# Kernel optimization log

Measured on AMD Instinct MI355X. Metric: run time of the kernel, lower is better.

Reference implementation:

```python
"""Hybrid decoder residual block (1 layer), causal.

Sub-layer 1 (token mixing): parallel branches on the same normalised, adaLN-modulated input.
  branch A: multi-scale retention (RetNet), chunkwise-recurrent form.
  branch B: dilated sliding-window softmax attention (LongNet mixture of dilations) with rotary,
            head groups (128,1), (512,4), (2048,16), groups combined by softmax denominators.
  One combined input projection feeds all head groups of both mixers; each branch is projected
  to D_MODEL, merged with per-channel sigmoid gates (one per branch), then one output projection.
Sub-layer 2 (channel mixing): gated MLP with a causal depthwise conv (width 3) before the activation.
Every sub-layer: RMSNorm -> adaLN shift/scale -> sub-layer -> RMSNorm -> adaLN gate -> residual add.

Inputs: x (BATCH, SEQ, D_MODEL) f32, c (BATCH, D_MODEL) f32, positions (BATCH, SEQ) int32,
        learned parameters stacked with a leading DEPTH axis.
Output: (BATCH, SEQ, D_MODEL).
"""
import jax, jax.numpy as jnp
from jax import lax
import numpy as np

D_MODEL = 2048
BATCH = 4
SEQ = 8192
DEPTH = 1

RET_HEADS = 8
RET_QK_DIM = 256
RET_V_DIM = 512
RET_CHUNK = 128
ATT_GROUPS = ((128, 1), (512, 4), (2048, 16))
ATT_HEADS_PER_GROUP = 6
ATT_HEAD_DIM = 128
ATT_BLOCK = 128
ROPE_THETA = 10000.0
D_FF = 5632
CONV_WIDTH = 3
NORM_EPS = 1e-6

N_ATT_GROUPS = len(ATT_GROUPS)
RET_QK_W = RET_HEADS * RET_QK_DIM
RET_V_W = RET_HEADS * RET_V_DIM
ATT_HEADS = N_ATT_GROUPS * ATT_HEADS_PER_GROUP
ATT_W = ATT_HEADS * ATT_HEAD_DIM
IN_PROJ_SIZES = (RET_QK_W, RET_QK_W, RET_V_W, RET_V_W, ATT_W, ATT_W, ATT_W)
IN_PROJ_W = sum(IN_PROJ_SIZES)
N_BRANCHES = 2


def rms_norm(x, gain):
    xf = x.astype(jnp.float32)
    y = xf * lax.rsqrt(jnp.mean(xf * xf, axis=-1, keepdims=True) + NORM_EPS)
    return (y * gain.astype(jnp.float32)).astype(x.dtype)


def modulate(h, shift, scale):
    return h * (1.0 + scale[:, None, :]) + shift[:, None, :]


def rotary(t, positions):
    d = t.shape[-1]
    inv_freq = ROPE_THETA ** (-jnp.arange(0, d, 2, dtype=jnp.float32) / d)
    ang = positions.astype(jnp.float32)[:, :, None] * inv_freq
    cos = jnp.cos(ang)[:, :, None, :]
    sin = jnp.sin(ang)[:, :, None, :]
    tf = t.astype(jnp.float32)
    t1, t2 = tf[..., : d // 2], tf[..., d // 2:]
    out = jnp.concatenate([t1 * cos - t2 * sin, t2 * cos + t1 * sin], axis=-1)
    return out.astype(t.dtype)


def in_projection(h, w_in):
    proj = h @ w_in
    return jnp.split(proj, list(np.cumsum(IN_PROJ_SIZES)[:-1]), axis=-1)


def retention_chunkwise(q, k, v):
    """Multi-scale retention, chunkwise recurrent form.
    q, k: (B, S, H, dk) (already rotated), v: (B, S, H, dv) -> (B, S, H, dv) float32."""
    B, S, H, dk = q.shape
    dv = v.shape[-1]
    C = RET_CHUNK
    N = S // C
    qf = q.astype(jnp.float32)
    kf = k.astype(jnp.float32) * (dk ** -0.5)
    vf = v.astype(jnp.float32)
    log_gamma = jnp.log1p(-jnp.exp2(-5.0 - jnp.arange(H, dtype=jnp.float32)))
    idx = jnp.arange(C, dtype=jnp.float32)
    dist = idx[:, None] - idx[None, :]
    decay_mat = jnp.where(dist[None] >= 0,
                          jnp.exp(jnp.maximum(dist, 0.0)[None] * log_gamma[:, None, None]), 0.0)
    xi = jnp.exp((idx[None, :] + 1.0) * log_gamma[:, None])
    zeta = jnp.exp((C - 1.0 - idx[None, :]) * log_gamma[:, None])
    gamma_c = jnp.exp(C * log_gamma)

    def to_chunks(t):
        return t.reshape(B, N, C, H, t.shape[-1]).transpose(1, 0, 3, 2, 4)

    def step(state, inp):
        qc, kc, vc = inp
        scores = jnp.einsum('bhid,bhjd->bhij', qc, kc) * decay_mat
        inner = jnp.einsum('bhij,bhjv->bhiv', scores, vc)
        cross = jnp.einsum('bhid,bhdv->bhiv', qc, state) * xi[None, :, :, None]
        new_state = state * gamma_c[None, :, None, None] + jnp.einsum(
            'bhjd,bhjv->bhdv', kc, vc * zeta[None, :, :, None])
        return new_state, inner + cross

    state0 = jnp.zeros((B, H, dk, dv), jnp.float32)
    _, out = lax.scan(step, state0, (to_chunks(qf), to_chunks(kf), to_chunks(vf)))
    return out.transpose(1, 0, 3, 2, 4).reshape(B, S, H, dv)


def dilated_window_attention(q, k, v, window, dilation):
    """Causal dilated sliding-window attention for one head group.
    Query t attends to t, t-r, t-2r, ..., t-window (r = dilation). Keys are gathered by stride:
    the sequence is split into r stride classes, in which the pattern is a contiguous causal band
    of span window/r, swept in blocks of ATT_BLOCK queries against the current and previous block.
    q, k, v: (B, S, H, dh). Returns out (B, S, H, dh) and log softmax denominator (B, S, H)."""
    B, S, H, dh = q.shape
    span = window // dilation
    L = ATT_BLOCK
    assert span <= L
    n = S // dilation
    nb = -(-n // L)
    n_pad = nb * L

    def to_classes(t):
        t = t.reshape(B, n, dilation, H, dh).transpose(0, 2, 3, 1, 4)
        t = jnp.pad(t, ((0, 0), (0, 0), (0, 0), (0, n_pad - n), (0, 0)))
        return t.reshape(B, dilation, H, nb, L, dh)

    def with_prev_block(t):
        prev = jnp.pad(t[:, :, :, :-1], ((0, 0), (0, 0), (0, 0), (1, 0), (0, 0), (0, 0)))
        return jnp.concatenate([prev, t], axis=4)

    qb = to_classes(q)
    kw = with_prev_block(to_classes(k))
    vw = with_prev_block(to_classes(v))
    s = jnp.einsum('brhnqd,brhnkd->brhnqk', qb, kw).astype(jnp.float32) * (dh ** -0.5)
    iq = jnp.arange(L)[:, None]
    ik = jnp.arange(2 * L)[None, :]
    blk = jnp.arange(nb)[:, None, None]
    dist = L + iq - ik
    kpos = blk * L - L + ik
    valid = (dist >= 0) & (dist <= span) & (kpos >= 0)
    s = jnp.where(valid, s, -jnp.inf)
    m = jnp.max(s, axis=-1, keepdims=True)
    p = jnp.exp(s - m)
    denom = jnp.sum(p, axis=-1, keepdims=True)
    o = jnp.einsum('brhnqk,brhnkd->brhnqd', p, vw.astype(jnp.float32)) / denom
    lse = (m + jnp.log(denom))[..., 0]
    o = o.reshape(B, dilation, H, n_pad, dh)[:, :, :, :n].transpose(0, 3, 1, 2, 4).reshape(B, S, H, dh)
    lse = lse.reshape(B, dilation, H, n_pad)[..., :n].transpose(0, 3, 1, 2).reshape(B, S, H)
    return o.astype(q.dtype), lse


def hybrid_mixer(h, positions, w_in, ret_norm_gain, w_ret_out, w_att_out,
                 w_branch_gate, b_branch_gate, w_mix_out):
    B, S, _ = h.shape
    rq, rk, rv, rg, aq, ak, av = in_projection(h, w_in)

    rq = rotary(rq.reshape(B, S, RET_HEADS, RET_QK_DIM), positions)
    rk = rotary(rk.reshape(B, S, RET_HEADS, RET_QK_DIM), positions)
    rv = rv.reshape(B, S, RET_HEADS, RET_V_DIM)
    ret = retention_chunkwise(rq, rk, rv)
    ret = ret * lax.rsqrt(jnp.mean(ret * ret, axis=-1, keepdims=True) + NORM_EPS)
    ret = (ret * ret_norm_gain.astype(jnp.float32)).astype(h.dtype).reshape(B, S, RET_V_W)
    y_ret = (jax.nn.silu(rg) * ret) @ w_ret_out

    aq = rotary(aq.reshape(B, S, ATT_HEADS, ATT_HEAD_DIM), positions)
    ak = rotary(ak.reshape(B, S, ATT_HEADS, ATT_HEAD_DIM), positions)
    av = av.reshape(B, S, ATT_HEADS, ATT_HEAD_DIM)
    outs, lses = [], []
    for g, (window, dilation) in enumerate(ATT_GROUPS):
        sl = slice(g * ATT_HEADS_PER_GROUP, (g + 1) * ATT_HEADS_PER_GROUP)
        o, lse = dilated_window_attention(aq[:, :, sl], ak[:, :, sl], av[:, :, sl], window, dilation)
        outs.append(o)
        lses.append(lse)
    alpha = jax.nn.softmax(jnp.stack(lses, axis=0), axis=0)
    att = jnp.concatenate([outs[g] * alpha[g][..., None].astype(h.dtype) for g in range(N_ATT_GROUPS)],
                          axis=2).reshape(B, S, ATT_W)
    y_att = att @ w_att_out

    gates = jax.nn.sigmoid(h @ w_branch_gate + b_branch_gate)
    g_ret, g_att = jnp.split(gates, N_BRANCHES, axis=-1)
    return (g_ret * y_ret + g_att * y_att) @ w_mix_out


def conv_ffn(h, w_ffn_up, conv_w, conv_b, w_ffn_down):
    S = h.shape[1]
    up = h @ w_ffn_up
    a, b = jnp.split(up, 2, axis=-1)
    a_pad = jnp.pad(a, ((0, 0), (CONV_WIDTH - 1, 0), (0, 0)))
    a_conv = conv_b
    for j in range(CONV_WIDTH):
        start = CONV_WIDTH - 1 - j
        a_conv = a_conv + conv_w[j] * a_pad[:, start:start + S]
    return (jax.nn.gelu(a_conv, approximate=True) * b) @ w_ffn_down


def setup_inputs(seed: int = 0) -> dict:
    key = jax.random.key(seed)
    ks = jax.random.split(key, 20)
    f32 = jnp.float32

    def nrm(k, shape, fan_in, mult=1.0):
        return jax.random.normal(k, shape, f32) * (mult * fan_in ** -0.5)

    def gain(k, shape):
        return 1.0 + 0.05 * jax.random.normal(k, shape, f32)

    return {
        "x": jax.random.normal(ks[0], (BATCH, SEQ, D_MODEL), f32),
        "c": jax.random.normal(ks[1], (BATCH, D_MODEL), f32),
        "positions": jnp.broadcast_to(jnp.arange(SEQ, dtype=jnp.int32)[None, :], (BATCH, SEQ)),
        "w_ada": nrm(ks[2], (DEPTH, D_MODEL, 6 * D_MODEL), D_MODEL, 0.5),
        "b_ada": 0.01 * jax.random.normal(ks[3], (DEPTH, 6 * D_MODEL), f32),
        "g_pre_mix": gain(ks[4], (DEPTH, D_MODEL)),
        "w_in": nrm(ks[5], (DEPTH, D_MODEL, IN_PROJ_W), D_MODEL),
        "ret_norm_gain": gain(ks[6], (DEPTH, RET_HEADS, RET_V_DIM)),
        "w_ret_out": nrm(ks[7], (DEPTH, RET_V_W, D_MODEL), RET_V_W),
        "w_att_out": nrm(ks[8], (DEPTH, ATT_W, D_MODEL), ATT_W),
        "w_branch_gate": nrm(ks[9], (DEPTH, D_MODEL, N_BRANCHES * D_MODEL), D_MODEL),
        "b_branch_gate": 0.01 * jax.random.normal(ks[10], (DEPTH, N_BRANCHES * D_MODEL), f32),
        "w_mix_out": nrm(ks[11], (DEPTH, D_MODEL, D_MODEL), D_MODEL),
        "g_post_mix": gain(ks[12], (DEPTH, D_MODEL)),
        "g_pre_ffn": gain(ks[13], (DEPTH, D_MODEL)),
        "w_ffn_up": nrm(ks[14], (DEPTH, D_MODEL, 2 * D_FF), D_MODEL),
        "conv_w": nrm(ks[15], (DEPTH, CONV_WIDTH, D_FF), CONV_WIDTH),
        "conv_b": 0.01 * jax.random.normal(ks[16], (DEPTH, D_FF), f32),
        "w_ffn_down": nrm(ks[17], (DEPTH, D_FF, D_MODEL), D_FF),
        "g_post_ffn": gain(ks[18], (DEPTH, D_MODEL)),
    }


def reference(x, c, positions, w_ada, b_ada, g_pre_mix, w_in, ret_norm_gain, w_ret_out, w_att_out,
              w_branch_gate, b_branch_gate, w_mix_out, g_post_mix, g_pre_ffn, w_ffn_up, conv_w,
              conv_b, w_ffn_down, g_post_ffn):
    cond = jax.nn.silu(c)
    for l in range(DEPTH):
        ada = cond @ w_ada[l] + b_ada[l]
        sh_m, sc_m, gt_m, sh_f, sc_f, gt_f = jnp.split(ada, 6, axis=-1)
        h = modulate(rms_norm(x, g_pre_mix[l]), sh_m, sc_m)
        y = hybrid_mixer(h, positions, w_in[l], ret_norm_gain[l], w_ret_out[l], w_att_out[l],
                         w_branch_gate[l], b_branch_gate[l], w_mix_out[l])
        x = x + gt_m[:, None, :] * rms_norm(y, g_post_mix[l])
        h = modulate(rms_norm(x, g_pre_ffn[l]), sh_f, sc_f)
        y = conv_ffn(h, w_ffn_up[l], conv_w[l], conv_b[l], w_ffn_down[l])
        x = x + gt_f[:, None, :] * rms_norm(y, g_post_ffn[l])
    return x
```

## Files before the change

kernel.hip:

```cpp
#include <hip/hip_runtime.h>
#include <hip/hip_cooperative_groups.h>
#include <cstdio>
#include <cstdint>
namespace cg = cooperative_groups;

#define DI __device__ __forceinline__
#define LAS __attribute__((address_space(3)))
typedef unsigned short bf16_t;
typedef short bf16x8 __attribute__((ext_vector_type(8)));
typedef short s16x4 __attribute__((ext_vector_type(4)));
typedef float f32x4 __attribute__((ext_vector_type(4)));
typedef unsigned u32x4 __attribute__((ext_vector_type(4)));
typedef unsigned u32x2 __attribute__((ext_vector_type(2)));

#ifndef PHMASK
#define PHMASK 0xFFFF
#endif
#ifndef N_LAUNCH_PER_PHASE
#define N_LAUNCH_PER_PHASE 0
#endif

constexpr int T_TOK = 32768, DM = 2048, SEQ = 8192, NB = 4;
constexpr int FF = 5632;
constexpr int LDS_BYTES = 139264;
// ... 365 lines not shown
    return v - v * __builtin_amdgcn_rcpf(e + 1.0f);
}
struct EpiConvAct {
    const bf16_t* A; bf16_t* ACT; const float* conv_w; const float* conv_b;
    DI void operator()(const AccT& acc, const Unit& u, int wr, int wc, int fr, int fq) const {
        const int rowbase = u.pm * 256 + wr * 64 + fr;
#pragma unroll
        for (int bj = 0; bj < 2; ++bj) {
            const int col = u.pn * 256 + bj * 128 + wc * 32 + 8 * fq;
            f32x4 w0[2], w1[2], w2[2], cb[2];
#pragma unroll
            for (int hh = 0; hh < 2; ++hh) { w0[hh] = *(const f32x4*)(conv_w + col + 4 * hh); w1[hh] = *(const f32x4*)(conv_w + FF + col + 4 * hh); w2[hh] = *(const f32x4*)(conv_w + 2 * FF + col + 4 * hh); cb[hh] = *(const f32x4*)(conv_b + col + 4 * hh); }
#pragma unroll
            for (int aim = 0; aim < 4; ++aim) { const int ai = aim >> 1, mb = (aim & 1) * 2;
                u32x4 a0[4], a1[4], a2[4];
#pragma unroll
                for (int m = mb; m < mb + 2; ++m) {
                    const int row = rowbase + ai * 128 + m * 16; const int sq = row & (SEQ - 1);
                    const bf16_t* pa = A + (size_t)row * FF + col;
                    a0[m] = *(const u32x4*)pa;
                    a1[m] = *(const u32x4*)(pa - (sq >= 1 ? FF : 0));
                    a2[m] = *(const u32x4*)(pa - (sq >= 2 ? 2 * FF : 0));
                }
#pragma unroll
                for (int m = mb; m < mb + 2; ++m) {
                    const int row = rowbase + ai * 128 + m * 16; const int sq = row & (SEQ - 1);
                    const float k1 = sq >= 1 ? 1.0f : 0.0f, k2 = sq >= 2 ? 1.0f : 0.0f;
                    const u32x4 x0 = a0[m], x1 = a1[m], x2 = a2[m];
                    const float f0[8] = {bflo(x0.x), bfhi(x0.x), bflo(x0.y), bfhi(x0.y), bflo(x0.z), bfhi(x0.z), bflo(x0.w), bfhi(x0.w)};
                    const float f1[8] = {bflo(x1.x), bfhi(x1.x), bflo(x1.y), bfhi(x1.y), bflo(x1.z), bfhi(x1.z), bflo(x1.w), bfhi(x1.w)};
                    const float f2[8] = {bflo(x2.x), bfhi(x2.x), bflo(x2.y), bfhi(x2.y), bflo(x2.z), bfhi(x2.z), bflo(x2.w), bfhi(x2.w)};
                    f32x4 o0, o1;
#pragma unroll
                    for (int j = 0; j < 4; ++j) {
                        const float c0 = cb[0][j] + w0[0][j] * f0[j] + k1 * (w1[0][j] * f1[j]) + k2 * (w2[0][j] * f2[j]);
                        const float c1 = cb[1][j] + w0[1][j] * f0[4 + j] + k1 * (w1[1][j] * f1[4 + j]) + k2 * (w2[1][j] * f2[4 + j]);
                        o0[j] = gelu_tanh(c0) * acc[ai][bj][m][0][j]; o1[j] = gelu_tanh(c1) * acc[ai][bj][m][1][j];
                    }
                    *(u32x4*)(ACT + (size_t)row * FF + col) = pack8(o0, o1);
                }
            }
        }
    }
};

DI int invperm32(int c) { return 16 * ((c >> 2) & 1) + 4 * (c >> 3) + (c & 3); }
DI int slot_std(int c) { return (c & ~31) | invperm32(c & 31); }
DI int slot_win(int c) {
    if (c >= 12288 && c < 16896) { const int tc = c & 255, hh = tc >> 7, bj = (tc >> 6) & 1, i64 = tc & 63, x = 64 * hh + i64; return (c & ~255) + 128 * bj + (x & ~31) + invperm32(x & 31); }
    return slot_std(c);
}
DI void transpose_item(const float* W, int K, int N, bf16_t* WT, int mode, LAS float* scr, int item, int lane) {
    const int nblk = N / 32, kb = item / nblk, nb = item % nblk, k0 = 64 * kb, n0 = 32 * nb;
#pragma unroll 8
    for (int i = 0; i < 32; ++i) { const int kk = 2 * i + (lane >> 5); scr[kk * 33 + (lane & 31)] = W[(size_t)(k0 + kk) * N + n0 + (lane & 31)]; }
    asm volatile("s_waitcnt lgkmcnt(0)" ::: "memory");
    const int c = lane & 7;
#pragma unroll
    for (int j = 0; j < 4; ++j) { const int n = (lane >> 3) + 8 * j; const LAS float* s = scr + (8 * c) * 33 + n;
        u32x4 o; o.x = cvt_pk_bf16(s[0 * 33], s[1 * 33]); o.y = cvt_pk_bf16(s[2 * 33], s[3 * 33]); o.z = cvt_pk_bf16(s[4 * 33], s[5 * 33]); o.w = cvt_pk_bf16(s[6 * 33], s[7 * 33]);
        const int drow = mode ? slot_win(n0 + n) : slot_std(n0 + n);
        *(u32x4*)(WT + (size_t)drow * K + k0 + 8 * c) = o; }
    asm volatile("s_waitcnt lgkmcnt(0)" ::: "memory");
}

DI void phase0(const Params& p, LAS unsigned char* lds) {
    const int tid = threadIdx.x, lane = tid & 63, wave = tid >> 6;
    LAS float* sc = (LAS float*)lds;
    LAS float* red = sc + 8192;
    float* ada = (float*)(p.ws + WS_ADA);
    for (int i = tid; i < 8192; i += 512) { const float v = p.c[i]; sc[i] = v / (1.0f + __expf(-v)); }
    __syncthreads();
    for (int cb = blockIdx.x; cb < 256; cb += gridDim.x) {
        if (lane < 48) {
            float a0 = 0.f, a1 = 0.f, a2 = 0.f, a3 = 0.f;
            const float* wp = p.w_ada + (size_t)(256 * wave) * 12288 + 48 * cb + lane;
#pragma unroll 8
            for (int k = 0; k < 256; ++k) { const float wv = wp[(size_t)k * 12288]; const int kk = 256 * wave + k;
                a0 += sc[kk] * wv; a1 += sc[2048 + kk] * wv; a2 += sc[4096 + kk] * wv; a3 += sc[6144 + kk] * wv; }
            red[(wave * 4 + 0) * 48 + lane] = a0; red[(wave * 4 + 1) * 48 + lane] = a1; red[(wave * 4 + 2) * 48 + lane] = a2; red[(wave * 4 + 3) * 48 + lane] = a3;
        }
        __syncthreads();
        if (tid < 192) { const int b = tid / 48, l = tid % 48; float s = 0.f;
#pragma unroll
            for (int w = 0; w < 8; ++w) s += red[(w * 4 + b) * 48 + l];
            ada[b * 12288 + 48 * cb + l] = s + p.b_ada[48 * cb + l]; }
        __syncthreads();
    }
    LAS float* scr = (LAS float*)(lds + 40960 + wave * 8448);
    const int gw = blockIdx.x * 8 + wave, NGW = gridDim.x * 8;
    constexpr int I_IN = (2048 / 64) * (19200 / 32), I_GATE = (2048 / 64) * (4096 / 32), I_RET = (4096 / 64) * (2048 / 32), I_ATT = (2304 / 64) * (2048 / 32),
                  I_MIX = (2048 / 64) * (2048 / 32), I_UP = (2048 / 64) * (11264 / 32), I_DOWN = (5632 / 64) * (2048 / 32);
    constexpr int NITEMS = I_IN + I_GATE + I_RET + I_ATT + I_MIX + I_UP + I_DOWN;
    for (int it = gw; it < NITEMS; it += NGW) {
        int r = it;
        if (r < I_IN) { transpose_item(p.w_in, 2048, 19200, (bf16_t*)(p.ws + WS_WIN), 1, scr, r, lane); continue; } r -= I_IN;
        if (r < I_GATE) { transpose_item(p.w_gate, 2048, 4096, (bf16_t*)(p.ws + WS_WGATE), 0, scr, r, lane); continue; } r -= I_GATE;
        if (r < I_RET) { transpose_item(p.w_ret_out, 4096, 2048, (bf16_t*)(p.ws + WS_WRET), 0, scr, r, lane); continue; } r -= I_RET;
        if (r < I_ATT) { transpose_item(p.w_att_out, 2304, 2048, (bf16_t*)(p.ws + WS_WATT), 0, scr, r, lane); continue; } r -= I_ATT;
        if (r < I_MIX) { transpose_item(p.w_mix, 2048, 2048, (bf16_t*)(p.ws + WS_WMIX), 0, scr, r, lane); continue; } r -= I_MIX;
        if (r < I_UP) { transpose_item(p.w_up, 2048, 11264, (bf16_t*)(p.ws + WS_WUP), 0, scr, r, lane); continue; } r -= I_UP;
        transpose_item(p.w_down, 5632, 2048, (bf16_t*)(p.ws + WS_WDOWN), 0, scr, r, lane);
    }
}

DI void phase_h(const Params& p) {
    const int lane = threadIdx.x & 63, wave = threadIdx.x >> 6;
    const float* ada = (const float*)(p.ws + WS_ADA); bf16_t* H = (bf16_t*)(p.ws + WS_H);
    for (int row = blockIdx.x * 8 + wave; row < T_TOK; row += gridDim.x * 8) {
        const float* xr = p.x + (size_t)row * DM; const int b = row / SEQ;
        f32x4 v[4][2]; float ss = 0.f;
#pragma unroll
        for (int it = 0; it < 4; ++it) { const int col = (it * 64 + lane) * 8; v[it][0] = *(const f32x4*)(xr + col); v[it][1] = *(const f32x4*)(xr + col + 4);
#pragma unroll
            for (int j = 0; j < 4; ++j) ss += v[it][0][j] * v[it][0][j] + v[it][1][j] * v[it][1][j]; }
        const float r = 1.0f / sqrtf(wave_sum(ss) * (1.0f / DM) + 1e-6f);
#pragma unroll
        for (int it = 0; it < 4; ++it) { const int col = (it * 64 + lane) * 8;
            f32x4 o[2];
#pragma unroll
            for (int hh = 0; hh < 2; ++hh) { const f32x4 g = *(const f32x4*)(p.g_pre_mix + col + 4 * hh), sh = *(const f32x4*)(ada + b * 12288 + col + 4 * hh), scl = *(const f32x4*)(ada + b * 12288 + 2048 + col + 4 * hh);
#pragma unroll
                for (int j = 0; j < 4; ++j) o[hh][j] = v[it][hh][j] * r * g[j] * (1.0f + scl[j]) + sh[j]; }
            *(u32x4*)(H + (size_t)row * DM + col) = pack8(o[0], o[1]); }
    }
}

DI void phase_postmix(const Params& p) {
    const int lane = threadIdx.x & 63, wave = threadIdx.x >> 6;
    const float* ada = (const float*)(p.ws + WS_ADA); const bf16_t* Y = (const bf16_t*)(p.ws + WS_Y); bf16_t* H2 = (bf16_t*)(p.ws + WS_H2);
    for (int row = blockIdx.x * 8 + wave; row < T_TOK; row += gridDim.x * 8) {
        const int b = row / SEQ; const float* ab = ada + b * 12288;
        f32x4 y[4][2]; float ss = 0.f;
#pragma unroll
        for (int it = 0; it < 4; ++it) { const int col = (it * 64 + lane) * 8; const u32x4 w = *(const u32x4*)(Y + (size_t)row * DM + col);
            y[it][0] = (f32x4){bflo(w.x), bfhi(w.x), bflo(w.y), bfhi(w.y)}; y[it][1] = (f32x4){bflo(w.z), bfhi(w.z), bflo(w.w), bfhi(w.w)};
#pragma unroll
            for (int j = 0; j < 4; ++j) ss += y[it][0][j] * y[it][0][j] + y[it][1][j] * y[it][1][j]; }
        const float ry = 1.0f / sqrtf(wave_sum(ss) * (1.0f / DM) + 1e-6f);
        float s1 = 0.f;
#pragma unroll
        for (int it = 0; it < 4; ++it) { const int col = (it * 64 + lane) * 8;
#pragma unroll
            for (int hh = 0; hh < 2; ++hh) { const f32x4 xv = *(const f32x4*)(p.x + (size_t)row * DM + col + 4 * hh), g = *(const f32x4*)(p.g_post_mix + col + 4 * hh), gt = *(const f32x4*)(ab + 4096 + col + 4 * hh);
                f32x4 o;
#pragma unroll
                for (int j = 0; j < 4; ++j) { o[j] = xv[j] + gt[j] * (y[it][hh][j] * ry * g[j]); s1 += o[j] * o[j]; }
                y[it][hh] = o; *(f32x4*)(p.out + (size_t)row * DM + col + 4 * hh) = o; } }
        const float r1 = 1.0f / sqrtf(wave_sum(s1) * (1.0f / DM) + 1e-6f);
#pragma unroll
        for (int it = 0; it < 4; ++it) { const int col = (it * 64 + lane) * 8; f32x4 o[2];
#pragma unroll
            for (int hh = 0; hh < 2; ++hh) { const f32x4 g = *(const f32x4*)(p.g_pre_ffn + col + 4 * hh), sh = *(const f32x4*)(ab + 6144 + col + 4 * hh), scl = *(const f32x4*)(ab + 8192 + col + 4 * hh);
#pragma unroll
                for (int j = 0; j < 4; ++j) o[hh][j] = y[it][hh][j] * r1 * g[j] * (1.0f + scl[j]) + sh[j]; }
            *(u32x4*)(H2 + (size_t)row * DM + col) = pack8(o[0], o[1]); }
    }
}

DI void phase_final(const Params& p) {
    const int lane = threadIdx.x & 63, wave = threadIdx.x >> 6;
    const float* ada = (const float*)(p.ws + WS_ADA); const bf16_t* Y = (const bf16_t*)(p.ws + WS_Y2);
    for (int row = blockIdx.x * 8 + wave; row < T_TOK; row += gridDim.x * 8) {
        const int b = row / SEQ; const float* ab = ada + b * 12288;
        f32x4 y[4][2]; float ss = 0.f;
#pragma unroll
        for (int it = 0; it < 4; ++it) { const int col = (it * 64 + lane) * 8; const u32x4 w = *(const u32x4*)(Y + (size_t)row * DM + col);
            y[it][0] = (f32x4){bflo(w.x), bfhi(w.x), bflo(w.y), bfhi(w.y)}; y[it][1] = (f32x4){bflo(w.z), bfhi(w.z), bflo(w.w), bfhi(w.w)};
#pragma unroll
            for (int j = 0; j < 4; ++j) ss += y[it][0][j] * y[it][0][j] + y[it][1][j] * y[it][1][j]; }
        const float ry = 1.0f / sqrtf(wave_sum(ss) * (1.0f / DM) + 1e-6f);
#pragma unroll
        for (int it = 0; it < 4; ++it) { const int col = (it * 64 + lane) * 8;
#pragma unroll
            for (int hh = 0; hh < 2; ++hh) { float* po = p.out + (size_t)row * DM + col + 4 * hh; const f32x4 xv = *(const f32x4*)po, g = *(const f32x4*)(p.g_post_ffn + col + 4 * hh), gt = *(const f32x4*)(ab + 10240 + col + 4 * hh);
                f32x4 o;
#pragma unroll
                for (int j = 0; j < 4; ++j) o[j] = xv[j] + gt[j] * (y[it][hh][j] * ry * g[j]);
                *(f32x4*)po = o; } }
    }
}

DI void phase_alpha(const Params& p) {
    bf16_t* att = (bf16_t*)(p.ws + WS_AQ); const float* lse = (const float*)(p.ws + WS_LSE);
    const int lane = threadIdx.x & 63, wave = threadIdx.x >> 6;
    for (int t = blockIdx.x * 8 + wave; t < T_TOK; t += gridDim.x * 8) {
        const float l = lse[(size_t)t * 18 + (lane < 18 ? lane : 0)];
        const int j = lane % 6;
        const float l0 = __shfl(l, j), l1 = __shfl(l, 6 + j), l2 = __shfl(l, 12 + j);
        const float mm = fmaxf(l0, fmaxf(l1, l2)); const float e0 = __expf(l0 - mm), e1 = __expf(l1 - mm), e2 = __expf(l2 - mm);
        const float al_lane = __expf(l - mm) / (e0 + e1 + e2);
        u32x4* row = (u32x4*)(att + (size_t)t * 2304);
        u32x4 w[5];
#pragma unroll
        for (int k = 0; k < 5; ++k) { const int ch = lane + 64 * k; if (ch < 288) w[k] = row[ch]; }
#pragma unroll
        for (int k = 0; k < 5; ++k) { const int ch = lane + 64 * k; const float al = __shfl(al_lane, (ch < 288 ? ch : 0) >> 4);
            if (ch < 288) { u32x4 o;
                o.x = cvt_pk_bf16(bflo(w[k].x) * al, bfhi(w[k].x) * al); o.y = cvt_pk_bf16(bflo(w[k].y) * al, bfhi(w[k].y) * al);
                o.z = cvt_pk_bf16(bflo(w[k].z) * al, bfhi(w[k].z) * al); o.w = cvt_pk_bf16(bflo(w[k].w) * al, bfhi(w[k].w) * al);
                row[ch] = o; } }
    }
}

DI void phase_retention(const Params& p, LAS unsigned char* lds, int cblk) {
    const int tid = threadIdx.x, lane = tid & 63, w = tid >> 6, fr = lane & 15, fq = lane >> 4;
    LAS unsigned char* Qs = lds; LAS unsigned char* Ks = lds + 33792; LAS unsigned char* Vs = lds + 67584; LAS unsigned char* St = lds + 76800; LAS unsigned char* Ps = lds + 110592;
    LAS float* red = (LAS float*)(lds + 119808);
    const bf16_t* rq = (const bf16_t*)(p.ws + WS_RQ); const bf16_t* rk = (const bf16_t*)(p.ws + WS_RK); bf16_t* rv = (bf16_t*)p.out; float* retss = (float*)(p.ws + WS_RETSS);
    for (int item = cblk; item < 256; item += gridDim.x) {
        const int q5 = item >> 3, bh = (item & 7) * 4 + (q5 & 3), slice = q5 >> 2, b = bh >> 3, h = bh & 7;
        const float lg = log1pf(-exp2f(-5.0f - (float)h));
        const float gamma_c = expf(64.0f * lg);
        const float xv = expf(-lg * (float)((tid >> 3) + 1));
        const float xo0 = expf(lg * (float)(32 * (w & 1) + fr + 1)), xo1 = expf(lg * (float)(32 * (w & 1) + 16 + fr + 1));
        const size_t tok0 = (size_t)b * SEQ;
        const bf16_t* qbase = rq + tok0 * 2048 + h * 256 + (tid & 31) * 8; const bf16_t* kbase = rk + tok0 * 2048 + h * 256 + (tid & 31) * 8;
        bf16_t* vbase = rv + tok0 * 4096 + h * 512 + slice * 64;
        u32x4 pq[4], pk[4], pv;
        f32x4 Sreg[2][4];
#pragma unroll
        for (int a = 0; a < 2; ++a)
#pragma unroll
            for (int bb = 0; bb < 4; ++bb) Sreg[a][bb] = (f32x4){0.f, 0.f, 0.f, 0.f};
        for (int i = tid; i < 33792 / 16; i += 512) ((LAS u32x4*)St)[i] = (u32x4){0u, 0u, 0u, 0u};
#define RET_LOAD(c) do { _Pragma("unroll") for (int i = 0; i < 4; ++i) { const int row = (tid + 512 * i) >> 5; \
            pq[i] = *(const u32x4*)(qbase + (size_t)(64 * (c) + row) * 2048); pk[i] = *(const u32x4*)(kbase + (size_t)(64 * (c) + row) * 2048); } \
            pv = *(const u32x4*)(vbase + (size_t)(64 * (c) + (tid >> 3)) * 4096 + (tid & 7) * 8); } while (0)
#define RET_STORE() do { _Pragma("unroll") for (int i = 0; i < 4; ++i) { const int e = tid + 512 * i, row = e >> 5, pc = e & 31; \
            *(LAS u32x4*)(Qs + row * 528 + pc * 16) = pq[i]; *(LAS u32x4*)(Ks + row * 528 + pc * 16) = pk[i]; } \
            { u32x4 o; o.x = cvt_pk_bf16(bflo(pv.x) * xv, bfhi(pv.x) * xv); o.y = cvt_pk_bf16(bflo(pv.y) * xv, bfhi(pv.y) * xv); \
              o.z = cvt_pk_bf16(bflo(pv.z) * xv, bfhi(pv.z) * xv); o.w = cvt_pk_bf16(bflo(pv.w) * xv, bfhi(pv.w) * xv); \
// ... 29 lines not shown
                    for (int dd = 0; dd < 2; ++dd)
#pragma unroll
                        for (int vt = 0; vt < 4; ++vt) Sreg[dd][vt] = mfma16(kt[dd], vf[vt], Sreg[dd][vt]);
                }
#pragma unroll
                for (int dd = 0; dd < 2; ++dd)
#pragma unroll
                    for (int vt = 0; vt < 4; ++vt) Sreg[dd][vt] *= gamma_c;
            }
            __syncthreads();
            {
                const int vt = w >> 1, it0 = (w & 1) * 2;
                f32x4 oa[2] = {(f32x4){0.f, 0.f, 0.f, 0.f}, (f32x4){0.f, 0.f, 0.f, 0.f}};
#pragma unroll
                for (int ks = 0; ks < 8; ++ks) {
                    const bf16x8 sf = *(const LAS bf16x8*)(St + (16 * vt + fr) * 528 + (32 * ks + 8 * fq) * 2);
#pragma unroll
                    for (int t = 0; t < 2; ++t) { const bf16x8 qf = *(const LAS bf16x8*)(Qs + (16 * (it0 + t) + fr) * 528 + (32 * ks + 8 * fq) * 2); oa[t] = mfma16(sf, qf, oa[t]); }
                }
#pragma unroll
                for (int ks = 0; ks < 2; ++ks) {
                    const int j0 = 32 * ks + 8 * fq + (fr >> 2);
                    LAS unsigned char* a0 = Vs + j0 * 144 + (16 * vt + 4 * (fr & 3)) * 2; const bf16x8 vf = tr_read2(a0, a0 + 4 * 144);
#pragma unroll
                    for (int t = 0; t < 2; ++t) { const bf16x8 pf = *(const LAS bf16x8*)(Ps + (16 * (it0 + t) + fr) * 144 + (32 * ks + 8 * fq) * 2); oa[t] = mfma16(vf, pf, oa[t]); }
                }
#pragma unroll
                for (int t = 0; t < 2; ++t) { const int iq = 16 * (it0 + t) + fr; oa[t] *= (t == 0 ? xo0 : xo1);
                    u32x2 o; o.x = cvt_pk_bf16(oa[t][0], oa[t][1]); o.y = cvt_pk_bf16(oa[t][2], oa[t][3]);
                    *(u32x2*)(vbase + (size_t)(64 * c + iq) * 4096 + 16 * vt + 4 * fq) = o;
                    float ss = (oa[t][0] * oa[t][0] + oa[t][1] * oa[t][1]) + (oa[t][2] * oa[t][2] + oa[t][3] * oa[t][3]);
                    ss += __shfl_xor(ss, 16); ss += __shfl_xor(ss, 32);
                    if (fq == 0) red[iq * 4 + vt] = ss; }
            }
            __syncthreads();
#pragma unroll
            for (int dd = 0; dd < 2; ++dd)
#pragma unroll
                for (int vt = 0; vt < 4; ++vt) { u32x2 o; o.x = cvt_pk_bf16(Sreg[dd][vt][0], Sreg[dd][vt][1]); o.y = cvt_pk_bf16(Sreg[dd][vt][2], Sreg[dd][vt][3]);
                    *(LAS u32x2*)(St + (16 * vt + fr) * 528 + (16 * (2 * w + dd) + 4 * fq) * 2) = o; }
            if (c + 1 < 128) RET_STORE();
            if (tid < 64) retss[((tok0 + 64 * c + tid) * 8 + h) * 8 + slice] = (red[tid * 4 + 0] + red[tid * 4 + 1]) + (red[tid * 4 + 2] + red[tid * 4 + 3]);
            __syncthreads();
        }
#undef RET_LOAD
#undef RET_STORE
    }
}

DI void phase_attention(const Params& p, LAS unsigned char* lds) {
    const int tid = threadIdx.x, lane = tid & 63, w = tid >> 6, fr = lane & 15, fq = lane >> 4;
    LAS unsigned char* Ks = lds; LAS unsigned char* Vs = lds + 69632;
    bf16_t* aq = (bf16_t*)(p.ws + WS_AQ); const bf16_t* ak = (const bf16_t*)(p.ws + WS_AK); const bf16_t* av = (const bf16_t*)(p.ws + WS_AV); float* lse = (float*)(p.ws + WS_LSE);
    for (int item = blockIdx.x; item < 4608; item += gridDim.x) {
        int rest = item; const int cbk = rest & 63; rest >>= 6; const int head = rest % 18, b = rest / 18;
        const int g = head / 6, rsh = 2 * g, r = 1 << rsh, cls = cbk & (r - 1), nb = cbk >> rsh;
        const int pq0 = nb * 128, pk0 = pq0 - 128;
        const size_t tokb = (size_t)b * SEQ;
#pragma unroll
        for (int i = 0; i < 8; ++i) { const int e = tid + 512 * i, row = e >> 4, pc = e & 15; const int pk = pk0 + row; const bool valid = pk >= 0;
            const size_t off = (tokb + (size_t)(valid ? pk : 0) * r + cls) * 2304 + head * 128 + pc * 8;
            u32x4 kv = *(const u32x4*)(ak + off), vv = *(const u32x4*)(av + off);
            if (!valid) { kv = (u32x4){0u, 0u, 0u, 0u}; vv = kv; }
            *(LAS u32x4*)(Ks + row * 272 + pc * 16) = kv; *(LAS u32x4*)(Vs + row * 272 + pc * 16) = vv; }
        const int qq = 16 * w + fr;
        const size_t tokq = tokb + (size_t)(pq0 + qq) * r + cls;
        bf16x8 qf[4];
        { const bf16_t* qp = aq + tokq * 2304 + head * 128 + 8 * fq;
#pragma unroll
          for (int ks = 0; ks < 4; ++ks) qf[ks] = *(const bf16x8*)(qp + 32 * ks); }
        __syncthreads();
        f32x4 sa[10];
#pragma unroll
        for (int kt = 0; kt < 10; ++kt) { sa[kt] = (f32x4){0.f, 0.f, 0.f, 0.f};
            const int krow = (w + kt < 16 ? 16 * (w + kt) : 240) + fr;
#pragma unroll
            for (int ks = 0; ks < 4; ++ks) { const bf16x8 kf = *(const LAS bf16x8*)(Ks + krow * 272 + (32 * ks + 8 * fq) * 2); sa[kt] = mfma16(kf, qf[ks], sa[kt]); } }
        const float sc2 = 0.08838834764831845f * 1.4426950408889634f;
        float mrow = -INFINITY;
#pragma unroll
        for (int kt = 0; kt < 10; ++kt)
#pragma unroll
            for (int j = 0; j < 4; ++j) { const int kk = 16 * (w + kt) + 4 * fq + j; const bool valid = (kk >= qq) && (kk <= qq + 128) && (pk0 + kk >= 0);
                const float sv = valid ? sa[kt][j] * sc2 : -INFINITY; sa[kt][j] = sv; mrow = fmaxf(mrow, sv); }
        mrow = fmaxf(mrow, __shfl_xor(mrow, 16)); mrow = fmaxf(mrow, __shfl_xor(mrow, 32));
        float lsum = 0.f;
        bf16x8 pf[5];
#pragma unroll
        for (int t = 0; t < 5; ++t) { f32x4 p0, p1;
#pragma unroll
            for (int j = 0; j < 4; ++j) { p0[j] = __builtin_amdgcn_exp2f(sa[2 * t][j] - mrow); p1[j] = __builtin_amdgcn_exp2f(sa[2 * t + 1][j] - mrow); lsum += p0[j] + p1[j]; }
            const u32x4 pk4 = pack8(p0, p1); pf[t] = __builtin_bit_cast(bf16x8, pk4); }
        lsum += __shfl_xor(lsum, 16); lsum += __shfl_xor(lsum, 32);
        f32x4 oa[8];
#pragma unroll
        for (int dt = 0; dt < 8; ++dt) oa[dt] = (f32x4){0.f, 0.f, 0.f, 0.f};
#pragma unroll
        for (int t = 0; t < 5; ++t) {
            const int k0 = 16 * (w + 2 * t) + 4 * fq + (fr >> 2); const int k1 = (w + 2 * t + 1 < 16) ? k0 + 16 : k0;
            LAS unsigned char* a0 = Vs + k0 * 272 + (4 * (fr & 3)) * 2; LAS unsigned char* a1 = Vs + k1 * 272 + (4 * (fr & 3)) * 2;
#pragma unroll
            for (int dt = 0; dt < 8; ++dt) { const bf16x8 vf = tr_read2(a0 + 32 * dt, a1 + 32 * dt); oa[dt] = mfma16(vf, pf[t], oa[dt]); }
        }
        const float inv = __builtin_amdgcn_rcpf(lsum);
        bf16_t* po = aq + tokq * 2304 + head * 128 + 4 * fq;
#pragma unroll
        for (int dt = 0; dt < 8; ++dt) { u32x2 o; o.x = cvt_pk_bf16(oa[dt][0] * inv, oa[dt][1] * inv); o.y = cvt_pk_bf16(oa[dt][2] * inv, oa[dt][3] * inv); *(u32x2*)(po + 16 * dt) = o; }
        if (fq == 0) lse[tokq * 18 + head] = mrow * 0.6931471805599453f + __logf(lsum);
        __syncthreads();
    }
}

constexpr size_t WS_BAR = 700000;
DI void grid_barrier(unsigned* bar, unsigned& nbar) {
    asm volatile("s_waitcnt vmcnt(0)" ::: "memory");
    __syncthreads();
    if (threadIdx.x == 0) {
        __builtin_amdgcn_fence(__ATOMIC_RELEASE, "agent");
        asm volatile("s_waitcnt vmcnt(0)" ::: "memory");
        const unsigned target = (nbar + 1u) * gridDim.x;
        __hip_atomic_fetch_add(bar, 1u, __ATOMIC_RELAXED, __HIP_MEMORY_SCOPE_AGENT);
        while (__hip_atomic_load(bar, __ATOMIC_RELAXED, __HIP_MEMORY_SCOPE_AGENT) < target) __builtin_amdgcn_s_sleep(1);
        __builtin_amdgcn_fence(__ATOMIC_ACQUIRE, "agent");
        asm volatile("s_waitcnt vmcnt(0)" ::: "memory");
    }
    __syncthreads();
    ++nbar;
}

constexpr int N_PHASES = 13;
__global__ void __launch_bounds__(512, 2) mega(Params p) {
    extern __shared__ __attribute__((aligned(16))) unsigned char shm[];
    LAS unsigned char* lds = (LAS unsigned char*)shm;
    unsigned char* ws = p.ws;
    const int G = gridDim.x, c = blockIdx.x;
    unsigned* bar = (unsigned*)(ws + WS_BAR); unsigned nbar = 0;
    int c_eff = c; unsigned my_xcd = 0, my_idx = 0;
    if (p.ph_hi - p.ph_lo > 1) {
        my_xcd = (unsigned)__builtin_amdgcn_s_getreg((3 << 11) | 20) & 0xFu;
        if (threadIdx.x == 0) my_idx = __hip_atomic_fetch_add(bar + 64 + 16 * (my_xcd & 7u), 1u, __ATOMIC_RELAXED, __HIP_MEMORY_SCOPE_AGENT);
        my_idx = (unsigned)__builtin_amdgcn_readfirstlane((int)my_idx);
    }
    if (p.ph_lo <= 0 && 0 < p.ph_hi) {
        if (0 > p.ph_lo) grid_barrier(bar, nbar);

#if (PHMASK >> 0) & 1
            phase0(p, lds);
#endif
    }
    if (p.ph_lo <= 1 && 1 < p.ph_hi) {
        if (1 > p.ph_lo) cg::this_grid().sync();
        if (p.ph_hi - p.ph_lo > 1) {
            LAS unsigned* cw = (LAS unsigned*)lds;
// ... 133 lines not shown
```

Measured before the change: 7.593 ms.

## Reuse K/V blocks across consecutive attention items and batch rows in norm phases

The attention phase now gives each block a contiguous range of items ordered so neighbouring query blocks are consecutive, and double-buffers K/V in LDS. The previous key block is reused instead of reloaded, which roughly halves the K/V global traffic. The row-wise norm/modulate phases now process two rows per wave with fast rsqrt to raise memory-level parallelism. The ada projection is restructured for vectorised f32x4 weight loads, and the transpose unroll is raised. Contiguous item ranges may cause load imbalance across blocks, and reuse relies on a __syncthreads ordering with the previous iteration.

```diff
diff --git a/kernel.hip b/kernel.hip
--- a/kernel.hip
+++ b/kernel.hip
@@ -441,7 +441,7 @@
 }
 DI void transpose_item(const float* W, int K, int N, bf16_t* WT, int mode, LAS float* scr, int item, int lane) {
     const int nblk = N / 32, kb = item / nblk, nb = item % nblk, k0 = 64 * kb, n0 = 32 * nb;
-#pragma unroll 8
+#pragma unroll 16
     for (int i = 0; i < 32; ++i) { const int kk = 2 * i + (lane >> 5); scr[kk * 33 + (lane & 31)] = W[(size_t)(k0 + kk) * N + n0 + (lane & 31)]; }
     asm volatile("s_waitcnt lgkmcnt(0)" ::: "memory");
     const int c = lane & 7;
@@ -461,19 +461,23 @@
     for (int i = tid; i < 8192; i += 512) { const float v = p.c[i]; sc[i] = v / (1.0f + __expf(-v)); }
     __syncthreads();
     for (int cb = blockIdx.x; cb < 256; cb += gridDim.x) {
-        if (lane < 48) {
-            float a0 = 0.f, a1 = 0.f, a2 = 0.f, a3 = 0.f;
-            const float* wp = p.w_ada + (size_t)(256 * wave) * 12288 + 48 * cb + lane;
+        {
+            const int rg = lane / 12, cq = lane - 12 * rg;
+            f32x4 a0 = {0.f, 0.f, 0.f, 0.f}, a1 = a0, a2 = a0, a3 = a0;
+            if (rg < 5) {
+                const float* wp = p.w_ada + 48 * cb + 4 * cq;
+#pragma unroll 13
+                for (int i = 0; i < 52; ++i) { const int kl = 5 * i + rg; if (kl < 256) { const int kk = 256 * wave + kl; const f32x4 wv = *(const f32x4*)(wp + (size_t)kk * 12288);
+                    a0 += sc[kk] * wv; a1 += sc[2048 + kk] * wv; a2 += sc[4096 + kk] * wv; a3 += sc[6144 + kk] * wv; } }
+                LAS float* rp = red + ((wave * 5 + rg) * 4) * 48 + 4 * cq;
+                *(LAS f32x4*)(rp) = a0; *(LAS f32x4*)(rp + 48) = a1; *(LAS f32x4*)(rp + 96) = a2; *(LAS f32x4*)(rp + 144) = a3;
+            }
+        }
+        __syncthreads();
+        if (tid < 192) { const int b = tid / 48, l = tid % 48; float sacc = 0.f;
 #pragma unroll 8
-            for (int k = 0; k < 256; ++k) { const float wv = wp[(size_t)k * 12288]; const int kk = 256 * wave + k;
-                a0 += sc[kk] * wv; a1 += sc[2048 + kk] * wv; a2 += sc[4096 + kk] * wv; a3 += sc[6144 + kk] * wv; }
-            red[(wave * 4 + 0) * 48 + lane] = a0; red[(wave * 4 + 1) * 48 + lane] = a1; red[(wave * 4 + 2) * 48 + lane] = a2; red[(wave * 4 + 3) * 48 + lane] = a3;
-        }
-        __syncthreads();
-        if (tid < 192) { const int b = tid / 48, l = tid % 48; float s = 0.f;
-#pragma unroll
-            for (int w = 0; w < 8; ++w) s += red[(w * 4 + b) * 48 + l];
-            ada[b * 12288 + 48 * cb + l] = s + p.b_ada[48 * cb + l]; }
+            for (int wg = 0; wg < 40; ++wg) sacc += red[(wg * 4 + b) * 48 + l];
+            ada[b * 12288 + 48 * cb + l] = sacc + p.b_ada[48 * cb + l]; }
         __syncthreads();
     }
     LAS float* scr = (LAS float*)(lds + 40960 + wave * 8448);
@@ -493,80 +497,112 @@
     }
 }
 
+constexpr int NR = 2;
 DI void phase_h(const Params& p) {
     const int lane = threadIdx.x & 63, wave = threadIdx.x >> 6;
     const float* ada = (const float*)(p.ws + WS_ADA); bf16_t* H = (bf16_t*)(p.ws + WS_H);
-    for (int row = blockIdx.x * 8 + wave; row < T_TOK; row += gridDim.x * 8) {
-        const float* xr = p.x + (size_t)row * DM; const int b = row / SEQ;
-        f32x4 v[4][2]; float ss = 0.f;
-#pragma unroll
-        for (int it = 0; it < 4; ++it) { const int col = (it * 64 + lane) * 8; v[it][0] = *(const f32x4*)(xr + col); v[it][1] = *(const f32x4*)(xr + col + 4);
-#pragma unroll
-            for (int j = 0; j < 4; ++j) ss += v[it][0][j] * v[it][0][j] + v[it][1][j] * v[it][1][j]; }
-        const float r = 1.0f / sqrtf(wave_sum(ss) * (1.0f / DM) + 1e-6f);
+    const int nw = gridDim.x * 8;
+    for (int row0 = blockIdx.x * 8 + wave; row0 < T_TOK; row0 += nw * NR) {
+        f32x4 v[NR][4][2]; float ss[NR];
+#pragma unroll
+        for (int q = 0; q < NR; ++q) { const float* xr = p.x + (size_t)(row0 + q * nw) * DM; ss[q] = 0.f;
+#pragma unroll
+            for (int it = 0; it < 4; ++it) { const int col = (it * 64 + lane) * 8; v[q][it][0] = *(const f32x4*)(xr + col); v[q][it][1] = *(const f32x4*)(xr + col + 4); } }
+#pragma unroll
+        for (int q = 0; q < NR; ++q) {
+#pragma unroll
+            for (int it = 0; it < 4; ++it)
+#pragma unroll
+                for (int j = 0; j < 4; ++j) ss[q] += v[q][it][0][j] * v[q][it][0][j] + v[q][it][1][j] * v[q][it][1][j];
+            ss[q] = __builtin_amdgcn_rsqf(wave_sum(ss[q]) * (1.0f / DM) + 1e-6f); }
 #pragma unroll
         for (int it = 0; it < 4; ++it) { const int col = (it * 64 + lane) * 8;
-            f32x4 o[2];
-#pragma unroll
-            for (int hh = 0; hh < 2; ++hh) { const f32x4 g = *(const f32x4*)(p.g_pre_mix + col + 4 * hh), sh = *(const f32x4*)(ada + b * 12288 + col + 4 * hh), scl = *(const f32x4*)(ada + b * 12288 + 2048 + col + 4 * hh);
-#pragma unroll
-                for (int j = 0; j < 4; ++j) o[hh][j] = v[it][hh][j] * r * g[j] * (1.0f + scl[j]) + sh[j]; }
-            *(u32x4*)(H + (size_t)row * DM + col) = pack8(o[0], o[1]); }
+            f32x4 g[2], sh[NR][2], scl[NR][2];
+#pragma unroll
+            for (int hh = 0; hh < 2; ++hh) { g[hh] = *(const f32x4*)(p.g_pre_mix + col + 4 * hh);
+#pragma unroll
+                for (int q = 0; q < NR; ++q) { const int b = (row0 + q * nw) / SEQ; sh[q][hh] = *(const f32x4*)(ada + b * 12288 + col + 4 * hh); scl[q][hh] = *(const f32x4*)(ada + b * 12288 + 2048 + col + 4 * hh); } }
+#pragma unroll
+            for (int q = 0; q < NR; ++q) { f32x4 o[2];
+#pragma unroll
+                for (int hh = 0; hh < 2; ++hh)
+#pragma unroll
+                    for (int j = 0; j < 4; ++j) o[hh][j] = v[q][it][hh][j] * ss[q] * g[hh][j] * (1.0f + scl[q][hh][j]) + sh[q][hh][j];
+                *(u32x4*)(H + (size_t)(row0 + q * nw) * DM + col) = pack8(o[0], o[1]); } }
     }
 }
 
 DI void phase_postmix(const Params& p) {
     const int lane = threadIdx.x & 63, wave = threadIdx.x >> 6;
     const float* ada = (const float*)(p.ws + WS_ADA); const bf16_t* Y = (const bf16_t*)(p.ws + WS_Y); bf16_t* H2 = (bf16_t*)(p.ws + WS_H2);
-    for (int row = blockIdx.x * 8 + wave; row < T_TOK; row += gridDim.x * 8) {
-        const int b = row / SEQ; const float* ab = ada + b * 12288;
-        f32x4 y[4][2]; float ss = 0.f;
-#pragma unroll
-        for (int it = 0; it < 4; ++it) { const int col = (it * 64 + lane) * 8; const u32x4 w = *(const u32x4*)(Y + (size_t)row * DM + col);
-            y[it][0] = (f32x4){bflo(w.x), bfhi(w.x), bflo(w.y), bfhi(w.y)}; y[it][1] = (f32x4){bflo(w.z), bfhi(w.z), bflo(w.w), bfhi(w.w)};
-#pragma unroll
-            for (int j = 0; j < 4; ++j) ss += y[it][0][j] * y[it][0][j] + y[it][1][j] * y[it][1][j]; }
-        const float ry = 1.0f / sqrtf(wave_sum(ss) * (1.0f / DM) + 1e-6f);
-        float s1 = 0.f;
-#pragma unroll
-        for (int it = 0; it < 4; ++it) { const int col = (it * 64 + lane) * 8;
-#pragma unroll
-            for (int hh = 0; hh < 2; ++hh) { const f32x4 xv = *(const f32x4*)(p.x + (size_t)row * DM + col + 4 * hh), g = *(const f32x4*)(p.g_post_mix + col + 4 * hh), gt = *(const f32x4*)(ab + 4096 + col + 4 * hh);
-                f32x4 o;
-#pragma unroll
-                for (int j = 0; j < 4; ++j) { o[j] = xv[j] + gt[j] * (y[it][hh][j] * ry * g[j]); s1 += o[j] * o[j]; }
-                y[it][hh] = o; *(f32x4*)(p.out + (size_t)row * DM + col + 4 * hh) = o; } }
-        const float r1 = 1.0f / sqrtf(wave_sum(s1) * (1.0f / DM) + 1e-6f);
-#pragma unroll
-        for (int it = 0; it < 4; ++it) { const int col = (it * 64 + lane) * 8; f32x4 o[2];
-#pragma unroll
-            for (int hh = 0; hh < 2; ++hh) { const f32x4 g = *(const f32x4*)(p.g_pre_ffn + col + 4 * hh), sh = *(const f32x4*)(ab + 6144 + col + 4 * hh), scl = *(const f32x4*)(ab + 8192 + col + 4 * hh);
-#pragma unroll
-                for (int j = 0; j < 4; ++j) o[hh][j] = y[it][hh][j] * r1 * g[j] * (1.0f + scl[j]) + sh[j]; }
-            *(u32x4*)(H2 + (size_t)row * DM + col) = pack8(o[0], o[1]); }
+    const int nw = gridDim.x * 8;
+    for (int row0 = blockIdx.x * 8 + wave; row0 < T_TOK; row0 += nw * NR) {
+        f32x4 y[NR][4][2], xv[NR][4][2]; float ry[NR], r1[NR];
+#pragma unroll
+        for (int q = 0; q < NR; ++q) { const size_t ro = (size_t)(row0 + q * nw) * DM;
+#pragma unroll
+            for (int it = 0; it < 4; ++it) { const int col = (it * 64 + lane) * 8; const u32x4 w = *(const u32x4*)(Y + ro + col);
+                y[q][it][0] = (f32x4){bflo(w.x), bfhi(w.x), bflo(w.y), bfhi(w.y)}; y[q][it][1] = (f32x4){bflo(w.z), bfhi(w.z), bflo(w.w), bfhi(w.w)};
+                xv[q][it][0] = *(const f32x4*)(p.x + ro + col); xv[q][it][1] = *(const f32x4*)(p.x + ro + col + 4); } }
+#pragma unroll
+        for (int q = 0; q < NR; ++q) { float ss = 0.f;
+#pragma unroll
+            for (int it = 0; it < 4; ++it)
+#pragma unroll
+                for (int j = 0; j < 4; ++j) ss += y[q][it][0][j] * y[q][it][0][j] + y[q][it][1][j] * y[q][it][1][j];
+            ry[q] = __builtin_amdgcn_rsqf(wave_sum(ss) * (1.0f / DM) + 1e-6f); }
+#pragma unroll
+        for (int q = 0; q < NR; ++q) { const int row = row0 + q * nw; const float* ab = ada + (row / SEQ) * 12288; float s1 = 0.f;
+#pragma unroll
+            for (int it = 0; it < 4; ++it) { const int col = (it * 64 + lane) * 8;
+#pragma unroll
+                for (int hh = 0; hh < 2; ++hh) { const f32x4 g = *(const f32x4*)(p.g_post_mix + col + 4 * hh), gt = *(const f32x4*)(ab + 4096 + col + 4 * hh);
+                    f32x4 o;
+#pragma unroll
+                    for (int j = 0; j < 4; ++j) { o[j] = xv[q][it][hh][j] + gt[j] * (y[q][it][hh][j] * ry[q] * g[j]); s1 += o[j] * o[j]; }
+                    y[q][it][hh] = o; *(f32x4*)(p.out + (size_t)row * DM + col + 4 * hh) = o; } }
+            r1[q] = __builtin_amdgcn_rsqf(wave_sum(s1) * (1.0f / DM) + 1e-6f); }
+#pragma unroll
+        for (int q = 0; q < NR; ++q) { const int row = row0 + q * nw; const float* ab = ada + (row / SEQ) * 12288;
+#pragma unroll
+            for (int it = 0; it < 4; ++it) { const int col = (it * 64 + lane) * 8; f32x4 o[2];
+#pragma unroll
+                for (int hh = 0; hh < 2; ++hh) { const f32x4 g = *(const f32x4*)(p.g_pre_ffn + col + 4 * hh), sh = *(const f32x4*)(ab + 6144 + col + 4 * hh), scl = *(const f32x4*)(ab + 8192 + col + 4 * hh);
+#pragma unroll
+                    for (int j = 0; j < 4; ++j) o[hh][j] = y[q][it][hh][j] * r1[q] * g[j] * (1.0f + scl[j]) + sh[j]; }
+                *(u32x4*)(H2 + (size_t)row * DM + col) = pack8(o[0], o[1]); } }
     }
 }
 
 DI void phase_final(const Params& p) {
     const int lane = threadIdx.x & 63, wave = threadIdx.x >> 6;
     const float* ada = (const float*)(p.ws + WS_ADA); const bf16_t* Y = (const bf16_t*)(p.ws + WS_Y2);
-    for (int row = blockIdx.x * 8 + wave; row < T_TOK; row += gridDim.x * 8) {
-        const int b = row / SEQ; const float* ab = ada + b * 12288;
-        f32x4 y[4][2]; float ss = 0.f;
-#pragma unroll
-        for (int it = 0; it < 4; ++it) { const int col = (it * 64 + lane) * 8; const u32x4 w = *(const u32x4*)(Y + (size_t)row * DM + col);
-            y[it][0] = (f32x4){bflo(w.x), bfhi(w.x), bflo(w.y), bfhi(w.y)}; y[it][1] = (f32x4){bflo(w.z), bfhi(w.z), bflo(w.w), bfhi(w.w)};
-#pragma unroll
-            for (int j = 0; j < 4; ++j) ss += y[it][0][j] * y[it][0][j] + y[it][1][j] * y[it][1][j]; }
-        const float ry = 1.0f / sqrtf(wave_sum(ss) * (1.0f / DM) + 1e-6f);
-#pragma unroll
-        for (int it = 0; it < 4; ++it) { const int col = (it * 64 + lane) * 8;
-#pragma unroll
-            for (int hh = 0; hh < 2; ++hh) { float* po = p.out + (size_t)row * DM + col + 4 * hh; const f32x4 xv = *(const f32x4*)po, g = *(const f32x4*)(p.g_post_ffn + col + 4 * hh), gt = *(const f32x4*)(ab + 10240 + col + 4 * hh);
-                f32x4 o;
-#pragma unroll
-                for (int j = 0; j < 4; ++j) o[j] = xv[j] + gt[j] * (y[it][hh][j] * ry * g[j]);
-                *(f32x4*)po = o; } }
+    const int nw = gridDim.x * 8;
+    for (int row0 = blockIdx.x * 8 + wave; row0 < T_TOK; row0 += nw * NR) {
+        f32x4 y[NR][4][2], xv[NR][4][2]; float ry[NR];
+#pragma unroll
+        for (int q = 0; q < NR; ++q) { const size_t ro = (size_t)(row0 + q * nw) * DM;
+#pragma unroll
+            for (int it = 0; it < 4; ++it) { const int col = (it * 64 + lane) * 8; const u32x4 w = *(const u32x4*)(Y + ro + col);
+                y[q][it][0] = (f32x4){bflo(w.x), bfhi(w.x), bflo(w.y), bfhi(w.y)}; y[q][it][1] = (f32x4){bflo(w.z), bfhi(w.z), bflo(w.w), bfhi(w.w)};
+                xv[q][it][0] = *(const f32x4*)(p.out + ro + col); xv[q][it][1] = *(const f32x4*)(p.out + ro + col + 4); } }
+#pragma unroll
+        for (int q = 0; q < NR; ++q) { float ss = 0.f;
+#pragma unroll
+            for (int it = 0; it < 4; ++it)
+#pragma unroll
+                for (int j = 0; j < 4; ++j) ss += y[q][it][0][j] * y[q][it][0][j] + y[q][it][1][j] * y[q][it][1][j];
+            ry[q] = __builtin_amdgcn_rsqf(wave_sum(ss) * (1.0f / DM) + 1e-6f); }
+#pragma unroll
+        for (int q = 0; q < NR; ++q) { const int row = row0 + q * nw; const float* ab = ada + (row / SEQ) * 12288;
+#pragma unroll
+            for (int it = 0; it < 4; ++it) { const int col = (it * 64 + lane) * 8;
+#pragma unroll
+                for (int hh = 0; hh < 2; ++hh) { const f32x4 g = *(const f32x4*)(p.g_post_ffn + col + 4 * hh), gt = *(const f32x4*)(ab + 10240 + col + 4 * hh);
+                    f32x4 o;
+#pragma unroll
+                    for (int j = 0; j < 4; ++j) o[j] = xv[q][it][hh][j] + gt[j] * (y[q][it][hh][j] * ry[q] * g[j]);
+                    *(f32x4*)(p.out + (size_t)row * DM + col + 4 * hh) = o; } } }
     }
 }
 
@@ -702,17 +738,28 @@
     const int tid = threadIdx.x, lane = tid & 63, w = tid >> 6, fr = lane & 15, fq = lane >> 4;
     LAS unsigned char* Ks = lds; LAS unsigned char* Vs = lds + 69632;
     bf16_t* aq = (bf16_t*)(p.ws + WS_AQ); const bf16_t* ak = (const bf16_t*)(p.ws + WS_AK); const bf16_t* av = (const bf16_t*)(p.ws + WS_AV); float* lse = (float*)(p.ws + WS_LSE);
-    for (int item = blockIdx.x; item < 4608; item += gridDim.x) {
-        int rest = item; const int cbk = rest & 63; rest >>= 6; const int head = rest % 18, b = rest / 18;
-        const int g = head / 6, rsh = 2 * g, r = 1 << rsh, cls = cbk & (r - 1), nb = cbk >> rsh;
+    const int per = (4608 + (int)gridDim.x - 1) / (int)gridDim.x, it_lo = (int)blockIdx.x * per, it_hi = (it_lo + per < 4608) ? it_lo + per : 4608;
+    int prev_key = -1;
+    for (int item = it_lo, cnt = 0; item < it_hi; ++item, ++cnt) {
+        const int bh = item >> 6, e64 = item & 63, head = bh % 18, b = bh / 18;
+        const int g = head / 6, rsh = 2 * g, r = 1 << rsh, nbc = 64 >> rsh, cls = e64 / nbc, nb = e64 - cls * nbc;
         const int pq0 = nb * 128, pk0 = pq0 - 128;
         const size_t tokb = (size_t)b * SEQ;
-#pragma unroll
-        for (int i = 0; i < 8; ++i) { const int e = tid + 512 * i, row = e >> 4, pc = e & 15; const int pk = pk0 + row; const bool valid = pk >= 0;
-            const size_t off = (tokb + (size_t)(valid ? pk : 0) * r + cls) * 2304 + head * 128 + pc * 8;
-            u32x4 kv = *(const u32x4*)(ak + off), vv = *(const u32x4*)(av + off);
-            if (!valid) { kv = (u32x4){0u, 0u, 0u, 0u}; vv = kv; }
-            *(LAS u32x4*)(Ks + row * 272 + pc * 16) = kv; *(LAS u32x4*)(Vs + row * 272 + pc * 16) = vv; }
+        const int scur = cnt & 1, sprev = scur ^ 1;
+        const bool reuse = (nb > 0) && (prev_key == item - 1);
+#pragma unroll
+        for (int i = 0; i < 4; ++i) { const int e = tid + 512 * i, row = e >> 4, pc = e & 15;
+            const size_t off = (tokb + (size_t)(pq0 + row) * r + cls) * 2304 + head * 128 + pc * 8;
+            const u32x4 kv = *(const u32x4*)(ak + off), vv = *(const u32x4*)(av + off);
+            *(LAS u32x4*)(Ks + (scur * 128 + row) * 272 + pc * 16) = kv; *(LAS u32x4*)(Vs + (scur * 128 + row) * 272 + pc * 16) = vv; }
+        if (!reuse) {
+#pragma unroll
+            for (int i = 0; i < 4; ++i) { const int e = tid + 512 * i, row = e >> 4, pc = e & 15;
+                u32x4 kv = {0u, 0u, 0u, 0u}, vv = kv;
+                if (nb > 0) { const size_t off = (tokb + (size_t)(pk0 + row) * r + cls) * 2304 + head * 128 + pc * 8; kv = *(const u32x4*)(ak + off); vv = *(const u32x4*)(av + off); }
+                *(LAS u32x4*)(Ks + (sprev * 128 + row) * 272 + pc * 16) = kv; *(LAS u32x4*)(Vs + (sprev * 128 + row) * 272 + pc * 16) = vv; }
+        }
+        prev_key = item;
         const int qq = 16 * w + fr;
         const size_t tokq = tokb + (size_t)(pq0 + qq) * r + cls;
         bf16x8 qf[4];
@@ -723,7 +770,8 @@
         f32x4 sa[10];
 #pragma unroll
         for (int kt = 0; kt < 10; ++kt) { sa[kt] = (f32x4){0.f, 0.f, 0.f, 0.f};
-            const int krow = (w + kt < 16 ? 16 * (w + kt) : 240) + fr;
+            const int T = (w + kt < 16) ? w + kt : 15;
+            const int krow = ((T < 8) ? sprev : scur) * 128 + 16 * (T & 7) + fr;
 #pragma unroll
             for (int ks = 0; ks < 4; ++ks) { const bf16x8 kf = *(const LAS bf16x8*)(Ks + krow * 272 + (32 * ks + 8 * fq) * 2); sa[kt] = mfma16(kf, qf[ks], sa[kt]); } }
         const float sc2 = 0.08838834764831845f * 1.4426950408889634f;
@@ -747,8 +795,9 @@
         for (int dt = 0; dt < 8; ++dt) oa[dt] = (f32x4){0.f, 0.f, 0.f, 0.f};
 #pragma unroll
         for (int t = 0; t < 5; ++t) {
-            const int k0 = 16 * (w + 2 * t) + 4 * fq + (fr >> 2); const int k1 = (w + 2 * t + 1 < 16) ? k0 + 16 : k0;
-            LAS unsigned char* a0 = Vs + k0 * 272 + (4 * (fr & 3)) * 2; LAS unsigned char* a1 = Vs + k1 * 272 + (4 * (fr & 3)) * 2;
+            const int T0 = w + 2 * t, T1 = (T0 + 1 < 16) ? T0 + 1 : T0;
+            const int r0 = ((T0 < 8) ? sprev : scur) * 128 + 16 * (T0 & 7) + 4 * fq + (fr >> 2), r1 = ((T1 < 8) ? sprev : scur) * 128 + 16 * (T1 & 7) + 4 * fq + (fr >> 2);
+            LAS unsigned char* a0 = Vs + r0 * 272 + (4 * (fr & 3)) * 2; LAS unsigned char* a1 = Vs + r1 * 272 + (4 * (fr & 3)) * 2;
 #pragma unroll
             for (int dt = 0; dt < 8; ++dt) { const bf16x8 vf = tr_read2(a0 + 32 * dt, a1 + 32 * dt); oa[dt] = mfma16(vf, pf[t], oa[dt]); }
         }
```

New measurement: 7.560 ms. About the same (-0.4%).
